# Kernel tuning notes

Hardware: AMD Instinct MI355X
Metric: run time of the kernel (lower is better)

The kernel has to match this reference:

```python
import jax, jax.numpy as jnp
from jax import lax

D_MODEL = 1024
BATCH = 1
SEQ = 16384
DEPTH = 4

GRID_W = 64
CTX_LEN = 256
N_MIXERS = 4
CTX_READERS = (0, 2)
N_PER_MIXER = tuple((DEPTH - k + N_MIXERS - 1) // N_MIXERS for k in range(N_MIXERS))
N_MOD = 9
D_FF = 2816
EPS = 1e-6
Q_BLOCK = 128
MLA_HEADS = 8
MLA_Q_LORA = 384
MLA_KV_LORA = 256
MLA_NOPE = 128
MLA_ROPE = 64
MLA_V = 128
MLA_SCALE = (MLA_NOPE + MLA_ROPE) ** -0.5
ROPE_BASE = 10000.0
ROPE_PAIRS_PER_AXIS = MLA_ROPE // 4
POOL_WINDOWS = (2, 4, 8, 16)
POOL_GROUPS = 4
POOL_GROUP = D_MODEL // POOL_GROUPS
NA_HEADS = 16
NA_HEAD_DIM = D_MODEL // NA_HEADS
NA_ROWS = 8
NA_COLS = 16
NA_SCALE = NA_HEAD_DIM ** -0.5
CONV_WIDTH = 3


def rms_norm(x):
    xf = x.astype(jnp.float32)
    return (xf * lax.rsqrt(jnp.mean(xf * xf, axis=-1, keepdims=True) + EPS)).astype(x.dtype)


def modulate(x, shift, scale):
    return rms_norm(x) * (1 + scale) + shift


def ada_params(cond, w, b):
    m = jax.nn.silu(cond) @ w + b
    return jnp.split(m[:, None, :], N_MOD, axis=-1)


def swiglu(h, w_in, w_out):
    g, u = jnp.split(h @ w_in, 2, axis=-1)
    return (jax.nn.silu(g) * u) @ w_out


def axial_rope_angles(T):
    t = jnp.arange(T)
    row = (t // GRID_W).astype(jnp.float32)
    col = (t % GRID_W).astype(jnp.float32)
    freqs = ROPE_BASE ** (-jnp.arange(ROPE_PAIRS_PER_AXIS, dtype=jnp.float32) / ROPE_PAIRS_PER_AXIS)
    return jnp.concatenate([row[:, None] * freqs, col[:, None] * freqs], axis=-1)


def rope_2d(x, ang):
    shape = (1, ang.shape[0]) + (1,) * (x.ndim - 3) + (ang.shape[1],)
    cos = jnp.cos(ang).reshape(shape)
    sin = jnp.sin(ang).reshape(shape)
    xp = x.astype(jnp.float32).reshape(x.shape[:-1] + (-1, 2))
    x0, x1 = xp[..., 0], xp[..., 1]
    out = jnp.stack([x0 * cos - x1 * sin, x0 * sin + x1 * cos], axis=-1)
    return out.reshape(x.shape).astype(x.dtype)


def mla_attention(qn, qr, kn, kr, v):
    B, T, H, _ = qn.shape
    blk = min(Q_BLOCK, T)
    nb = T // blk

    def to_blocks(a):
        return jnp.moveaxis(a.reshape((B, nb, blk) + a.shape[2:]), 1, 0)

    def one_block(qs):
        qn_b, qr_b = qs
        s = (jnp.einsum('bqhd,bkhd->bhqk', qn_b, kn) + jnp.einsum('bqhr,bkr->bhqk', qr_b, kr)) * MLA_SCALE
        p = jax.nn.softmax(s.astype(jnp.float32), axis=-1).astype(v.dtype)
        return jnp.einsum('bhqk,bkhd->bqhd', p, v)

    o = lax.map(one_block, (to_blocks(qn), to_blocks(qr)))
    return jnp.moveaxis(o, 0, 1).reshape(B, T, H * MLA_V)


def mla_mixer(hx, hc, ang, ctx_out, w_dq, g_dq, w_uq, w_dkv, g_dkv, w_uk, w_uv, g_qn, g_qr, g_kn, g_kr, w_o):
    def queries(h):
        cq = rms_norm(h @ w_dq) * g_dq
        q = jnp.einsum('btr,rhd->bthd', cq, w_uq)
        return rms_norm(q[..., :MLA_NOPE]) * g_qn, rms_norm(q[..., MLA_NOPE:]) * g_qr

    def keys_values(h):
        kv = h @ w_dkv
        ckv = rms_norm(kv[..., :MLA_KV_LORA]) * g_dkv
        kn = rms_norm(jnp.einsum('btr,rhd->bthd', ckv, w_uk)) * g_kn
        kr = rms_norm(kv[..., MLA_KV_LORA:]) * g_kr
        v = jnp.einsum('btr,rhd->bthd', ckv, w_uv)
        return kn, kr, v

    qn, qr = queries(hx)
    qr = rope_2d(qr, ang)
    kn, kr, v = keys_values(hx)
    kr = rope_2d(kr, ang)
    kn_c, kr_c, v_c = keys_values(hc)
    o = mla_attention(qn, qr,
                      jnp.concatenate([kn_c, kn], axis=1),
                      jnp.concatenate([kr_c, kr], axis=1),
                      jnp.concatenate([v_c, v], axis=1))
    yx = o @ w_o
    yc = None
    if ctx_out:
        qn_c, qr_c = queries(hc)
        yc = mla_attention(qn_c, qr_c, kn_c, kr_c, v_c) @ w_o
    return yx, yc


def pool_mixer(h, w_pool, scale):
    B, T, D = h.shape
    hg = h.reshape(B, T, POOL_GROUPS, POOL_GROUP)
    hf = hg.astype(jnp.float32)
    cs = jnp.concatenate([jnp.zeros((B, 1, POOL_GROUPS, POOL_GROUP), jnp.float32), jnp.cumsum(hf, axis=1)], axis=1)
    t = jnp.arange(T)[:, None]
    half = jnp.array(POOL_WINDOWS, dtype=jnp.int32)[None, :] // 2
    lo = jnp.clip(t - half, 0, T)
    hi = jnp.clip(t + half, 0, T)
    g_idx = jnp.arange(POOL_GROUPS)
    win_sum = cs[:, hi, g_idx] - cs[:, lo, g_idx]
    mean = win_sum / (hi - lo).astype(jnp.float32)[None, :, :, None]
    y = (mean - hf).astype(h.dtype)
    return jnp.einsum('btgc,gcd->btgd', y, w_pool).reshape(B, T, D) * scale


def dense_attention(q, k, v, scale):
    s = jnp.einsum('bqhd,bkhd->bhqk', q, k) * scale
    p = jax.nn.softmax(s.astype(jnp.float32), axis=-1).astype(v.dtype)
    return jnp.einsum('bhqk,bkhd->bqhd', p, v)


def na_mixer(hx, hc, ctx_out, w_qkv, g_q, g_k, rpb, w_o):
    B, S, D = hx.shape
    rows = S // GRID_W
    kr_win = min(NA_ROWS, rows)
    w = w_qkv.reshape(D, 3, NA_HEADS, NA_HEAD_DIM)
    pl = jnp.einsum('btd,dnhe->btnhe', hx, w)
    q = rms_norm(pl[:, :, 0]) * g_q
    k = rms_norm(pl[:, :, 1]) * g_k
    v = pl[:, :, 2]
    pc = jnp.einsum('btd,dnhe->btnhe', hc, w[:, 1:])
    k_c = rms_norm(pc[:, :, 0]) * g_k
    v_c = pc[:, :, 1]

    qg = q.reshape(B, rows, GRID_W, NA_HEADS, NA_HEAD_DIM)
    kg = k.reshape(B, rows, GRID_W, NA_HEADS, NA_HEAD_DIM)
    vg = v.reshape(B, rows, GRID_W, NA_HEADS, NA_HEAD_DIM)
    cols = jnp.arange(GRID_W)
    col_start = jnp.clip(cols - NA_COLS // 2, 0, GRID_W - NA_COLS)
    col_idx = col_start[:, None] + jnp.arange(NA_COLS)[None, :]
    dc_idx = col_idx - cols[:, None] + (NA_COLS - 1)
    n_loc = kr_win * NA_COLS

    def one_row(r):
        rs = jnp.clip(r - kr_win // 2, 0, rows - kr_win)
        q_r = lax.dynamic_index_in_dim(qg, r, axis=1, keepdims=False)
        k_sel = lax.dynamic_slice_in_dim(kg, rs, kr_win, axis=1)[:, :, col_idx]
        v_sel = lax.dynamic_slice_in_dim(vg, rs, kr_win, axis=1)[:, :, col_idx]
        dr_idx = rs + jnp.arange(kr_win) - r + (NA_ROWS - 1)
        bias = rpb[:, dr_idx[:, None, None], dc_idx[None, :, :]].transpose(0, 2, 1, 3)
        s_loc = jnp.einsum('bqhd,biqjhd->bhqij', q_r, k_sel) * NA_SCALE + bias
        s_ctx = jnp.einsum('bqhd,bkhd->bhqk', q_r, k_c) * NA_SCALE
        s = jnp.concatenate([s_loc.reshape(B, NA_HEADS, GRID_W, n_loc), s_ctx], axis=-1)
        p = jax.nn.softmax(s.astype(jnp.float32), axis=-1).astype(v.dtype)
        p_loc = p[..., :n_loc].reshape(B, NA_HEADS, GRID_W, kr_win, NA_COLS)
        return (jnp.einsum('bhqij,biqjhd->bqhd', p_loc, v_sel)
                + jnp.einsum('bhqk,bkhd->bqhd', p[..., n_loc:], v_c))

    o = lax.map(one_row, jnp.arange(rows))
    yx = jnp.moveaxis(o, 0, 1).reshape(B, S, D) @ w_o
    yc = None
    if ctx_out:
        q_c = rms_norm(jnp.einsum('btd,dhe->bthe', hc, w[:, 0])) * g_q
        yc = dense_attention(q_c, k_c, v_c, NA_SCALE).reshape(hc.shape) @ w_o
    return yx, yc


def conv_mixer(h, w_in, w_conv, w_out):
    b_gate, c_gate, u = jnp.split(h @ w_in, 3, axis=-1)
    z = lax.conv_general_dilated(c_gate * u, w_conv[:, None, :], window_strides=(1,),
                                 padding=((CONV_WIDTH // 2, CONV_WIDTH // 2),),
                                 dimension_numbers=('NWC', 'WIO', 'NWC'),
                                 feature_group_count=h.shape[-1])
    return (b_gate * z) @ w_out


def setup_inputs(seed: int = 0) -> dict:
    key = jax.random.key(seed)
    ks = iter(jax.random.split(key, 40))
    D = D_MODEL
    nA, nB, nC, nD = N_PER_MIXER

    def nrm(shape, scale):
        return scale * jax.random.normal(next(ks), shape, jnp.float32)

    def gain(shape):
        return 1.0 + 0.02 * jax.random.normal(next(ks), shape, jnp.float32)

    return {
        "x": nrm((BATCH, SEQ, D), 1.0),
        "c": nrm((BATCH, D), 1.0),
        "ctx": nrm((BATCH, CTX_LEN, D), 1.0),
        "c_ctx": nrm((D,), 1.0),
        "mod_w": nrm((DEPTH, D, N_MOD * D), 0.5 * D ** -0.5),
        "mod_b": nrm((DEPTH, N_MOD * D), 0.01),
        "ffn_w_in": nrm((DEPTH, 2, D, 2 * D_FF), D ** -0.5),
        "ffn_w_out": nrm((DEPTH, 2, D_FF, D), D_FF ** -0.5),
        "mla_w_dq": nrm((nA, D, MLA_Q_LORA), D ** -0.5),
        "mla_g_dq": gain((nA, MLA_Q_LORA)),
        "mla_w_uq": nrm((nA, MLA_Q_LORA, MLA_HEADS, MLA_NOPE + MLA_ROPE), MLA_Q_LORA ** -0.5),
        "mla_w_dkv": nrm((nA, D, MLA_KV_LORA + MLA_ROPE), D ** -0.5),
        "mla_g_dkv": gain((nA, MLA_KV_LORA)),
        "mla_w_uk": nrm((nA, MLA_KV_LORA, MLA_HEADS, MLA_NOPE), MLA_KV_LORA ** -0.5),
        "mla_w_uv": nrm((nA, MLA_KV_LORA, MLA_HEADS, MLA_V), MLA_KV_LORA ** -0.5),
        "mla_g_qn": gain((nA, MLA_NOPE)),
        "mla_g_qr": gain((nA, MLA_ROPE)),
        "mla_g_kn": gain((nA, MLA_NOPE)),
        "mla_g_kr": gain((nA, MLA_ROPE)),
        "mla_w_o": nrm((nA, MLA_HEADS * MLA_V, D), (MLA_HEADS * MLA_V) ** -0.5),
        "pool_w": nrm((nB, POOL_GROUPS, POOL_GROUP, POOL_GROUP), POOL_GROUP ** -0.5),
        "pool_scale": 1.0 + 0.1 * jax.random.normal(next(ks), (nB, D), jnp.float32),
        "na_w_qkv": nrm((nC, D, 3 * NA_HEADS * NA_HEAD_DIM), D ** -0.5),
        "na_g_q": gain((nC, NA_HEAD_DIM)),
        "na_g_k": gain((nC, NA_HEAD_DIM)),
        "na_rpb": nrm((nC, NA_HEADS, 2 * NA_ROWS - 1, 2 * NA_COLS - 1), 0.1),
        "na_w_o": nrm((nC, NA_HEADS * NA_HEAD_DIM, D), (NA_HEADS * NA_HEAD_DIM) ** -0.5),
        "conv_w_in": nrm((nD, D, 3 * D), D ** -0.5),
        "conv_w": nrm((nD, CONV_WIDTH, D), CONV_WIDTH ** -0.5),
        "conv_w_out": nrm((nD, D, D), D ** -0.5),
    }


def reference(x, c, ctx, c_ctx, mod_w, mod_b, ffn_w_in, ffn_w_out,
              mla_w_dq, mla_g_dq, mla_w_uq, mla_w_dkv, mla_g_dkv, mla_w_uk, mla_w_uv,
              mla_g_qn, mla_g_qr, mla_g_kn, mla_g_kr, mla_w_o,
              pool_w, pool_scale,
              na_w_qkv, na_g_q, na_g_k, na_rpb, na_w_o,
              conv_w_in, conv_w, conv_w_out):
    B, S, _ = x.shape
    ang = axial_rope_angles(S)
    h_ctx = ctx
    for i in range(DEPTH):
        kind = i % N_MIXERS
        j = i // N_MIXERS
        reads_ctx = kind in CTX_READERS
        ctx_after = any((l % N_MIXERS) in CTX_READERS for l in range(i + 1, DEPTH))
        ctx_live = reads_ctx or ctx_after
        mx = ada_params(c, mod_w[i], mod_b[i])
        x = x + 0.5 * mx[2] * swiglu(modulate(x, mx[0], mx[1]), ffn_w_in[i, 0], ffn_w_out[i, 0])
        hx = modulate(x, mx[3], mx[4])
        hc = None
        if ctx_live:
# ... rest of the reference not shown
```

## Files before the change

### kernel.hip

```cpp
#include <hip/hip_runtime.h>
#include <hip/hip_cooperative_groups.h>
#include <cstdio>
#include <cstdint>
namespace cg = cooperative_groups;
__device__ __forceinline__ int opaque_tid() { int t = (int)threadIdx.x; asm volatile("" : "+v"(t)); return t; }
#define LAS __attribute__((address_space(3)))
#define XB_TMO      128
#define XB_XCNT(j)  (256  + 64 * (j))
#define XB_XSUB(j)  (1280 + 64 * (j))
#define XB_XGEN(j)  (2304 + 64 * (j))
#define XB_TOP      3328
#define XB_TOPGEN   3392
#define XCD_BAR_WORDS 3456
#define XB_SPIN_CAP (1u << 18)

__device__ __forceinline__ unsigned xb_ld(unsigned* p)              { return __hip_atomic_load(p, __ATOMIC_RELAXED, __HIP_MEMORY_SCOPE_AGENT); }
__device__ __forceinline__ unsigned xb_add(unsigned* p, unsigned v) { return __hip_atomic_fetch_add(p, v, __ATOMIC_RELAXED, __HIP_MEMORY_SCOPE_AGENT); }
__device__ __forceinline__ unsigned xb_xcc_id() { return (unsigned)__builtin_amdgcn_s_getreg((3 << 11) | 20) & 0xFu; }
#define XB_SPIN(cond, bar) do { unsigned _sp = 0; while (cond) { __builtin_amdgcn_s_sleep(1); \
    if ((++_sp & 255u) == 0u) { if (xb_ld(&(bar)[XB_TMO])) break; if (_sp > XB_SPIN_CAP) { atomicAdd(&(bar)[XB_TMO], 1u); break; } } } } while (0)

struct XcdBarrier {
    unsigned* bar; unsigned x;
    volatile LAS unsigned* st;
// ... 283 lines not shown
};
struct EpiResid {
    static constexpr bool PERM = true, AFTER_DRAIN = false;
    const float* xin; float* xout; const float* gate; float coef; int row_base; int out_row_off; int in_row_off;
    __device__ __forceinline__ void operator()(const f32x4 (&acc)[2][2][4][2], const Unit& u, int wr, int wc, int fr, int fq) const {
        const int row0 = row_base + u.pm * 256 + wr * 64 + fr, col0 = u.pn * 256 + wc * 32 + 8 * fq;
        f32x4 gv[2][2];
#pragma unroll
        for (int bj = 0; bj < 2; ++bj)
#pragma unroll
            for (int n = 0; n < 2; ++n) gv[bj][n] = *(const f32x4*)(gate + col0 + bj * 128 + 4 * n) * coef;
#pragma unroll
        for (int ai = 0; ai < 2; ++ai)
#pragma unroll
            for (int m = 0; m < 4; ++m) { const int row = row0 + ai * 128 + m * 16;
                const float* xi = xin + (size_t)(row - in_row_off) * D + col0; float* xo = xout + (size_t)(row - out_row_off) * D + col0;
#pragma unroll
                for (int bj = 0; bj < 2; ++bj)
#pragma unroll
                    for (int n = 0; n < 2; ++n) { const f32x4 xv = *(const f32x4*)(xi + bj * 128 + 4 * n);
                        *(f32x4*)(xo + bj * 128 + 4 * n) = xv + gv[bj][n] * acc[ai][bj][m][n]; } }
    }
};
struct EpiNaQK {
    static constexpr bool PERM = true, AFTER_DRAIN = false;
    bf16_t* QN; bf16_t* KN; const float* g_q; const float* g_k; float qscale;
    __device__ __forceinline__ void operator()(const f32x4 (&acc)[2][2][4][2], const Unit& u, int wr, int wc, int fr, int fq) const {
        const int hh = u.pn * 4 + wc; const bool isq = hh < 16; const int h = hh & 15;
        const float* g = isq ? g_q : g_k; const float sc = isq ? qscale : 1.f;
        bf16_t* outb = (isq ? QN : KN) + (size_t)h * MT * 64;
        f32x4 gv[2][2];
#pragma unroll
        for (int bj = 0; bj < 2; ++bj)
#pragma unroll
            for (int n = 0; n < 2; ++n) gv[bj][n] = *(const f32x4*)(g + 32 * bj + 8 * fq + 4 * n) * sc;
        const int row0 = u.pm * 256 + wr * 64 + fr;
#pragma unroll
        for (int ai = 0; ai < 2; ++ai)
#pragma unroll
            for (int m = 0; m < 4; ++m) { const int row = row0 + ai * 128 + m * 16;
                float ss = 0.f;
#pragma unroll
                for (int bj = 0; bj < 2; ++bj)
#pragma unroll
                    for (int n = 0; n < 2; ++n) { const f32x4 v = acc[ai][bj][m][n]; ss += (v[0] * v[0] + v[1] * v[1]) + (v[2] * v[2] + v[3] * v[3]); }
                ss += __shfl_xor(ss, 16); ss += __shfl_xor(ss, 32);
                const float rinv = rsqrtf(ss * (1.f / 64.f) + EPS);
#pragma unroll
                for (int bj = 0; bj < 2; ++bj) { const f32x4 v0 = acc[ai][bj][m][0] * gv[bj][0] * rinv, v1 = acc[ai][bj][m][1] * gv[bj][1] * rinv;
                    u32x4 w; w.x = pk2(v0[0], v0[1]); w.y = pk2(v0[2], v0[3]); w.z = pk2(v1[0], v1[1]); w.w = pk2(v1[2], v1[3]);
                    *(u32x4*)(outb + (size_t)row * 64 + 32 * bj + 8 * fq) = w; } }
    }
};
template <class Epi>
__device__ __forceinline__ void run_gemm(LAS unsigned char* lds, const bf16_t* A, const bf16_t* Bt, int M, int N, int K, const Epi& E, int rot) {
    pg8::Gemm g{A, Bt, M, N, K}; pg8::StaticOrder S; S.init(M, N, (int)gridDim.x, (int)((blockIdx.x + (unsigned)rot) % gridDim.x));
    pg8::gemm_phase<Epi, pg8::StaticOrder, true, true>(lds, g, S, E);
}

template <int K>
__device__ __forceinline__ void ctx_resid(LAS unsigned char* lds, const bf16_t* __restrict__ A, const bf16_t* __restrict__ Bt, const float* Xin, float* X,
                                          const float* __restrict__ gate, float coef) {
    const int tid = opaque_tid(), wave = tid >> 6, lane = tid & 63, fr = lane & 15, fq = lane >> 4;
    LAS float* part = (LAS float*)lds;
    constexpr int kw = K / 8;
    for (int p = blockIdx.x; p < 256; p += gridDim.x) {
        const int rb = p >> 4, cb = p & 15;
        f32x4 acc[4];
#pragma unroll
        for (int j = 0; j < 4; ++j) acc[j] = (f32x4){0.f, 0.f, 0.f, 0.f};
        const bf16_t* ap = A + (size_t)(16 * rb + fr) * K + wave * kw + 8 * fq;
        const bf16_t* bp = Bt + (size_t)(64 * cb + fr) * K + wave * kw + 8 * fq;
        const int erow = tid >> 5, ecol = (tid & 31) * 2; const size_t xo = (size_t)(16 * rb + erow) * D + 64 * cb + ecol;
        f32v2 xv = *(const f32v2*)(Xin + xo); const f32v2 gvv = *(const f32v2*)(gate + 64 * cb + ecol);
#pragma unroll
        for (int k = 0; k < kw; k += 32) {
            const bf16x8 a = *(const bf16x8*)(ap + k);
#pragma unroll
            for (int j = 0; j < 4; ++j) { const bf16x8 b = *(const bf16x8*)(bp + (size_t)(16 * j) * K + k); acc[j] = __builtin_amdgcn_mfma_f32_16x16x32_bf16(b, a, acc[j], 0, 0, 0); }
        }
#pragma unroll
        for (int j = 0; j < 4; ++j) *(LAS f32x4*)(part + (wave * 16 + fr) * 64 + 16 * j + 4 * fq) = acc[j];
        __syncthreads();
        { float s0 = 0.f, s1 = 0.f;
#pragma unroll
            for (int w = 0; w < 8; ++w) { const f32v2 v = *(const LAS f32v2*)(part + (w * 16 + erow) * 64 + ecol); s0 += v.x; s1 += v.y; }
            xv.x += coef * gvv.x * s0; xv.y += coef * gvv.y * s1; *(f32v2*)(X + xo) = xv; }
        __syncthreads();
    }
}

__device__ __forceinline__ void tr_item(const float* __restrict__ W, int ldw, int k0, int sc0, bf16_t* __restrict__ WT, int ldt, int dr0, int dc0,
                                        const float* __restrict__ scale, LAS float* scr, int lane) {
#pragma unroll 16
    for (int i = 0; i < 32; ++i) { const int kk = 2 * i + (lane >> 5); scr[kk * 33 + (lane & 31)] = W[(size_t)(k0 + kk) * ldw + sc0 + (lane & 31)]; }
    LDS_WAIT();
    const int c = lane & 7;
#pragma unroll
    for (int j = 0; j < 4; ++j) { const int n = (lane >> 3) + 8 * j; const LAS float* s = scr + (8 * c) * 33 + n;
        const float sc = scale ? scale[dr0 + n] : 1.f;
        u32x4 o; o.x = pk2(s[0 * 33] * sc, s[1 * 33] * sc); o.y = pk2(s[2 * 33] * sc, s[3 * 33] * sc); o.z = pk2(s[4 * 33] * sc, s[5 * 33] * sc); o.w = pk2(s[6 * 33] * sc, s[7 * 33] * sc);
        *(u32x4*)(WT + (size_t)(dr0 + n) * ldt + dc0 + k0 + 8 * c) = o; }
    LDS_WAIT();
}
struct ConvCtx { long base; int gw, ngw, lane; LAS float* scr; };
__device__ __forceinline__ void conv_job(ConvCtx& c, const float* W, int ldw, int K, int sc0, int ncols, bf16_t* WT, int ldt, int dr0, int dc0, const float* scale, int mode) {
    const int nblk = ncols / 32; const long n_items = (long)(K / 64) * nblk;
    long rem = ((long)c.gw - c.base) % c.ngw; if (rem < 0) rem += c.ngw;
    for (long g = c.base + rem; g < c.base + n_items; g += c.ngw) {
        const int it = (int)(g - c.base), kb = it / nblk, nb = it % nblk, n0 = 32 * nb;
        int src_col = sc0 + n0;
        if (mode == 1) { const int pn = n0 >> 8, bj = (n0 >> 7) & 1, j0 = n0 & 127; src_col = bj * DFF + 128 * pn + j0; }
        if (mode == 2) { const int pn = n0 >> 8, bj = (n0 >> 7) & 1, wcc = (n0 >> 5) & 3; src_col = sc0 + (pn * 4 + wcc) * 64 + 32 * bj; }
        tr_item(W, ldw, 64 * kb, src_col, WT, ldt, dr0 + n0, dc0, scale, c.scr, c.lane);
    }
    c.base += n_items;
}

__device__ __forceinline__ void norm_phase(const float* __restrict__ Xc, const float* __restrict__ Xl, bf16_t* __restrict__ H, const float* __restrict__ modL, int i_shift, int i_scale, int row_begin) {
    const int tid_ = opaque_tid(), lane = tid_ & 63, gw = blockIdx.x * NWAVE + (tid_ >> 6), ngw = gridDim.x * NWAVE;
    for (int row = row_begin + gw; row < MT; row += ngw) {
        const float* mp = modL + (row >= CTX ? 9216 : 0);
        const f32x4* xr = (const f32x4*)(row >= CTX ? Xl + (size_t)(row - CTX) * D : Xc + (size_t)row * D) + lane;
        f32x4 v[4]; float ss = 0.f;
#pragma unroll
        for (int j = 0; j < 4; ++j) { v[j] = xr[64 * j]; ss += (v[j].x * v[j].x + v[j].y * v[j].y) + (v[j].z * v[j].z + v[j].w * v[j].w); }
        const float rinv = rsqrtf(wave_sum(ss) * (1.f / D) + EPS);
        u32x2* o = (u32x2*)(H + (size_t)row * D) + lane;
#pragma unroll
        for (int j = 0; j < 4; ++j) {
            const f32x4 sh = *((const f32x4*)(mp + i_shift * D) + lane + 64 * j), sc = *((const f32x4*)(mp + i_scale * D) + lane + 64 * j);
            const f32x4 h = v[j] * rinv * (sc + 1.f) + sh;
            u32x2 w; w.x = pk2(h.x, h.y); w.y = pk2(h.z, h.w); o[64 * j] = w; }
    }
}

__device__ __forceinline__ float rope_elem(float val, float oth, int e, int t) {
    if (t < 0) return val;
    const int p = e >> 1, fi = p & 15;
    const float freq = __builtin_amdgcn_exp2f(-(float)fi * (13.287712379549449f / 16.f));
    const float pos = (p < 16) ? (float)(t >> 6) : (float)(t & 63);
    const float rev = pos * freq * 0.15915494309189535f, fr_ = rev - floorf(rev);
    const float sn = __builtin_amdgcn_sinf(fr_), cs = __builtin_amdgcn_cosf(fr_);
    return (e & 1) ? (oth * sn + val * cs) : (val * cs - oth * sn);
}

__device__ __forceinline__ void mla_na_phase(const bf16_t* __restrict__ R, bf16_t* __restrict__ CQN, bf16_t* __restrict__ CKVN, bf16_t* __restrict__ KF,
                                             const float* __restrict__ g_dq, const float* __restrict__ g_dkv, const float* __restrict__ g_kr) {
    const int tid_ = opaque_tid(), lane = tid_ & 63, gw = blockIdx.x * NWAVE + (tid_ >> 6), ngw = gridDim.x * NWAVE;
    for (int rowa = gw; rowa < MT; rowa += 2 * ngw) {
        int rows[2] = {rowa, min(rowa + ngw, MT - 1)};
        unsigned q[2][3]; u32x2 kv[2]; float kr[2], ss[2], sk[2], sr[2];
#pragma unroll
        for (int u = 0; u < 2; ++u) { const bf16_t* r = R + (size_t)rows[u] * 768;
#pragma unroll
            for (int j = 0; j < 3; ++j) q[u][j] = *((const unsigned*)r + lane + 64 * j);
            kv[u] = *((const u32x2*)(r + 384) + lane); kr[u] = bf1(r[640 + lane]); }
#pragma unroll
        for (int u = 0; u < 2; ++u) { float s_ = 0.f;
#pragma unroll
            for (int j = 0; j < 3; ++j) { const float a = bf_lo(q[u][j]), b = bf_hi(q[u][j]); s_ += a * a + b * b; }
            ss[u] = s_;
            const float k0 = bf_lo(kv[u].x), k1 = bf_hi(kv[u].x), k2 = bf_lo(kv[u].y), k3 = bf_hi(kv[u].y);
            sk[u] = k0 * k0 + k1 * k1 + k2 * k2 + k3 * k3; sr[u] = kr[u] * kr[u]; }
#pragma unroll
// ... 36 lines not shown
            *((unsigned*)(KF + ((size_t)h * MT + row) * 192) + lane) = pk2(c * r3 * gk0, d * r3 * gk1);
        }
    }
}
__device__ __forceinline__ void na_norm_phase(const bf16_t* __restrict__ R, bf16_t* __restrict__ QN, bf16_t* __restrict__ KN,
                                              const float* __restrict__ g_q, const float* __restrict__ g_k, float qscale) {
    const int tid_ = opaque_tid(), lane = tid_ & 63, gw = blockIdx.x * NWAVE + (tid_ >> 6), ngw = gridDim.x * NWAVE;
    const int e0 = 8 * (lane & 7);
    for (int row = gw; row < MT; row += ngw) {
#pragma unroll
        for (int j = 0; j < 4; ++j) {
            const u32x4 v = *((const u32x4*)(R + (size_t)row * 2048 + j * 512) + lane);
            float f[8] = {bf_lo(v.x), bf_hi(v.x), bf_lo(v.y), bf_hi(v.y), bf_lo(v.z), bf_hi(v.z), bf_lo(v.w), bf_hi(v.w)};
            float ss = 0.f;
#pragma unroll
            for (int i = 0; i < 8; ++i) ss += f[i] * f[i];
            ss += __shfl_xor(ss, 1); ss += __shfl_xor(ss, 2); ss += __shfl_xor(ss, 4);
            const float rinv = rsqrtf(ss * (1.f / 64.f) + EPS);
            const int seg = j * 8 + (lane >> 3);
            const bool isq = seg < 16; const int h = seg & 15;
            const float* g = isq ? g_q : g_k; const float sc = isq ? rinv * qscale : rinv;
            u32x4 w; w.x = pk2(f[0] * sc * g[e0], f[1] * sc * g[e0 + 1]); w.y = pk2(f[2] * sc * g[e0 + 2], f[3] * sc * g[e0 + 3]);
            w.z = pk2(f[4] * sc * g[e0 + 4], f[5] * sc * g[e0 + 5]); w.w = pk2(f[6] * sc * g[e0 + 6], f[7] * sc * g[e0 + 7]);
            *(u32x4*)((isq ? QN : KN) + ((size_t)h * MT + row) * 64 + e0) = w;
        }
    }
}
template <int G>
__device__ __forceinline__ void pool_group(const bf16_t* __restrict__ H, bf16_t* __restrict__ Y) {
    constexpr int HALF = 1 << G, W = 2 * HALF;
    const long n = (long)MT * 32, stride = (long)gridDim.x * NTHR;
    for (long idx = (long)blockIdx.x * NTHR + opaque_tid(); idx < n; idx += stride) {
        const int row = (int)(idx >> 5), ch = G * 32 + (int)(idx & 31);
        const int base = row >= CTX ? CTX : 0, T = row >= CTX ? SEQ : CTX, ts = row - base;
        const int lo = max(ts - HALF, 0), hi = min(ts + HALF, T);
        u32x4 v[W];
#pragma unroll
        for (int j = 0; j < W; ++j) { const int r = min(max(ts - HALF + j, 0), T - 1); v[j] = *((const u32x4*)(H + (size_t)(base + r) * D) + ch); }
        const u32x4 c = *((const u32x4*)(H + (size_t)row * D) + ch);
        float s[8] = {0, 0, 0, 0, 0, 0, 0, 0};
#pragma unroll
        for (int j = 0; j < W; ++j) { const int r = ts - HALF + j; const float wgt = (r >= lo && r < hi) ? 1.f : 0.f;
            s[0] += wgt * bf_lo(v[j].x); s[1] += wgt * bf_hi(v[j].x); s[2] += wgt * bf_lo(v[j].y); s[3] += wgt * bf_hi(v[j].y);
            s[4] += wgt * bf_lo(v[j].z); s[5] += wgt * bf_hi(v[j].z); s[6] += wgt * bf_lo(v[j].w); s[7] += wgt * bf_hi(v[j].w); }
        const float inv = 1.f / (float)(hi - lo);
        u32x4 w; w.x = pk2(s[0] * inv - bf_lo(c.x), s[1] * inv - bf_hi(c.x)); w.y = pk2(s[2] * inv - bf_lo(c.y), s[3] * inv - bf_hi(c.y));
        w.z = pk2(s[4] * inv - bf_lo(c.z), s[5] * inv - bf_hi(c.z)); w.w = pk2(s[6] * inv - bf_lo(c.w), s[7] * inv - bf_hi(c.w));
        *((u32x4*)(Y + (size_t)row * D) + ch) = w;
    }
}
__device__ __forceinline__ void pool_phase(const bf16_t* __restrict__ H, bf16_t* __restrict__ Y) {
    pool_group<0>(H, Y); pool_group<1>(H, Y); pool_group<2>(H, Y); pool_group<3>(H, Y);
}
__device__ __forceinline__ void conv_phase(const bf16_t* __restrict__ R, bf16_t* __restrict__ G, const float* __restrict__ cw) {
    const long n = (long)MT * 128, stride = (long)gridDim.x * NTHR;
    for (long idx = (long)CTX * 128 + (long)blockIdx.x * NTHR + opaque_tid(); idx < n; idx += stride) {
        const int row = (int)(idx >> 7), ch = (int)(idx & 127);
        const int lo = row >= CTX ? CTX : 0, hi = row >= CTX ? MT : CTX;
        float z[8] = {0, 0, 0, 0, 0, 0, 0, 0};
#pragma unroll
        for (int k = 0; k < 3; ++k) { const int r = row + k - 1;
            if (r >= lo && r < hi) {
                const u32x4 c = *((const u32x4*)(R + (size_t)r * 3072 + 1024) + ch), u = *((const u32x4*)(R + (size_t)r * 3072 + 2048) + ch);
                const f32x4 w0 = *((const f32x4*)(cw + k * D) + 2 * ch), w1 = *((const f32x4*)(cw + k * D) + 2 * ch + 1);
                z[0] += w0.x * bf_lo(c.x) * bf_lo(u.x); z[1] += w0.y * bf_hi(c.x) * bf_hi(u.x); z[2] += w0.z * bf_lo(c.y) * bf_lo(u.y); z[3] += w0.w * bf_hi(c.y) * bf_hi(u.y);
                z[4] += w1.x * bf_lo(c.z) * bf_lo(u.z); z[5] += w1.y * bf_hi(c.z) * bf_hi(u.z); z[6] += w1.z * bf_lo(c.w) * bf_lo(u.w); z[7] += w1.w * bf_hi(c.w) * bf_hi(u.w); } }
        const u32x4 b = *((const u32x4*)(R + (size_t)row * 3072) + ch);
        u32x4 w; w.x = pk2(z[0] * bf_lo(b.x), z[1] * bf_hi(b.x)); w.y = pk2(z[2] * bf_lo(b.y), z[3] * bf_hi(b.y));
        w.z = pk2(z[4] * bf_lo(b.z), z[5] * bf_hi(b.z)); w.w = pk2(z[6] * bf_lo(b.w), z[7] * bf_hi(b.w));
        *((u32x4*)(G + (size_t)row * D) + ch) = w;
    }
}

template <int DQK, int DV, bool NA>
__device__ __forceinline__ void attn_phase(LAS unsigned char* lds, const bf16_t* __restrict__ Q, const bf16_t* __restrict__ Kf, const bf16_t* __restrict__ VT,
                                           bf16_t* __restrict__ O, const float* __restrict__ rpb, int H, bool with_ctx) {
    constexpr int KSTR = (DQK + 8) * 2, VSTR = (64 + 8) * 2, KBUF = 64 * KSTR, VBUF = DV * VSTR;
    constexpr int KCH = DQK / 8, NKL = 64 * KCH / NTHR, NVL = DV * 8 / NTHR, NKS = DQK / 16, NDV = DV / 32;
    constexpr int RPB_OFF = 2 * KBUF + 2 * VBUF;
    const int tid = opaque_tid(), wave = tid >> 6, lane = tid & 63, r = lane & 31, hh = lane >> 5;
    LAS float* rpbL = (LAS float*)(lds + RPB_OFF);
    const int nbig = 64 * H, nunits = with_ctx ? 65 * H : 64 * H;
    for (int u = blockIdx.x; u < nunits; u += gridDim.x) {
        int head, qb;
        if (u < nbig) { const int b = u & 255, rnd = u >> 8, xcd = b & 7, slot = b >> 3; head = xcd + 8 * (rnd >> 1); qb = 1 + (rnd & 1) * 32 + slot; }
        else { head = u - nbig; qb = 0; }
        int nloc = 0, rlo = 0, NT;
        if (!NA) NT = (qb == 0) ? 4 : 260;
        else { if (qb > 0) { const int r0 = 4 * (qb - 1); rlo = min(max(r0 - 4, 0), 248); const int rhi = min(max(r0 - 1, 0), 248) + 7; nloc = rhi - rlo + 1; } NT = nloc + 4; }
#define TILE_ROW0(t) (!NA ? 64 * (t) : ((t) < nloc ? CTX + 64 * (rlo + (t)) : 64 * ((t) - nloc)))
        const int qrow = 256 * qb + 32 * wave + r;
        const int rq = 4 * (qb - 1) + (wave >> 1), cq = 32 * (wave & 1) + r;
        const int rs = min(max(rq - 4, 0), 248), cs = min(max(cq - 8, 0), 48);
        bf16x8 qf[NKS];
#pragma unroll
        for (int ks = 0; ks < NKS; ++ks) qf[ks] = *(const bf16x8*)(Q + ((size_t)head * MT + qrow) * DQK + 16 * ks + 8 * hh);
        u32x4 kreg[NKL], vreg[NVL];
#define ATT_LOAD(t) do { const int row0_ = TILE_ROW0(t); \
        _Pragma("unroll") for (int i = 0; i < NKL; ++i) { const int c_ = tid + NTHR * i, kr_ = c_ / KCH, kc_ = c_ % KCH; kreg[i] = *(const u32x4*)(Kf + ((size_t)head * MT + row0_ + kr_) * DQK + kc_ * 8); } \
        _Pragma("unroll") for (int i = 0; i < NVL; ++i) { const int c_ = tid + NTHR * i, vr_ = c_ >> 3, vc_ = c_ & 7; vreg[i] = *(const u32x4*)(VT + (size_t)(head * DV + vr_) * MT + row0_ + vc_ * 8); } } while (0)
#define ATT_STORE(buf) do { \
        _Pragma("unroll") for (int i = 0; i < NKL; ++i) { const int c_ = tid + NTHR * i, kr_ = c_ / KCH, kc_ = c_ % KCH; *(LAS u32x4*)(lds + (buf) * KBUF + kr_ * KSTR + kc_ * 16) = kreg[i]; } \
        _Pragma("unroll") for (int i = 0; i < NVL; ++i) { const int c_ = tid + NTHR * i, vr_ = c_ >> 3, vc_ = c_ & 7; *(LAS u32x4*)(lds + 2 * KBUF + (buf) * VBUF + vr_ * VSTR + vc_ * 16) = vreg[i]; } } while (0)
        ATT_LOAD(0); ATT_STORE(0);
        if (NA) { for (int i = tid; i < 15 * 31; i += NTHR) rpbL[i] = rpb[head * (15 * 31) + i] * LOG2E; }
        __syncthreads();
        float mrun = -INFINITY, lsum = 0.f;
        f32x16 o[NDV];
#pragma unroll
        for (int d = 0; d < NDV; ++d)
#pragma unroll
            for (int i = 0; i < 16; ++i) o[d][i] = 0.f;
        for (int t = 0; t < NT; ++t) {
            const int cur = t & 1;
            if (t + 1 < NT) ATT_LOAD(t + 1);
            bool active = true; int rr = 0; const bool local = NA && (t < nloc);
            if (local) { rr = rlo + t; active = (rr >= rs) && (rr < rs + 8); }
            if (active) {
                f32x16 s[2];
#pragma unroll
// ... 174 lines not shown
    }
}

struct Args { const float* in[30]; float* out; unsigned char* ws; int ph_lo, ph_hi; };

typedef const __attribute__((address_space(4))) Args* ArgsP;
__device__ __forceinline__ ArgsP get_args() { ArgsP p = (ArgsP)__builtin_amdgcn_kernarg_segment_ptr(); asm volatile("" : "+s"(p)); return p; }
#define WSP(T, off) ((T*)(ws + (off)))

#define PHASE_BEGIN if (ph >= lo && ph < hi) { ArgsP ap = get_args(); unsigned char* ws = ap->ws; (void)ws;
#define PHASE_END   if (ph + 1 < hi) xcd_barrier(bar); } ++ph;
#define P_X WSP(float, WS_X)
#define P_H WSP(bf16_t, WS_H)
#define P_BIG WSP(bf16_t, WS_BIG)
#define P_MIX WSP(bf16_t, WS_MIX)
#define P_QF WSP(bf16_t, WS_QF)
#define P_KF WSP(bf16_t, WS_KF)
#define P_VT WSP(bf16_t, WS_VT)
#define P_MODL (WSP(float, WS_MOD) + (size_t)L * 2 * 9216)
template <int L>
__device__ __forceinline__ void layer_body(const XcdBarrier& bar, LAS unsigned char* lds, int& ph, const int lo, const int hi) {
    constexpr bool CTX_A = (L <= 2);
    constexpr bool CTX_B = (L <= 1);
    constexpr int RB_A = CTX_A ? 0 : CTX, M_A = CTX_A ? MT : SEQ;
    constexpr int RB_B = CTX_B ? 0 : CTX, M_B = CTX_B ? MT : SEQ;
    PHASE_BEGIN for (int rep = 0; rep < REP_NORM; ++rep) norm_phase((L == 0) ? ap->in[2] : P_X, (L == 0) ? ap->in[0] : P_X + (size_t)CTX * D, P_H, P_MODL, 0, 1, RB_A); PHASE_END
    PHASE_BEGIN for (int rep = 0; rep < REP_FFNIN; ++rep) { EpiSwiglu E{P_BIG, DFF, RB_A}; run_gemm(lds, P_H + (size_t)RB_A * D, WSP(bf16_t, WS_WIN) + (size_t)(2 * L) * 5632 * 1024, M_A, 2 * DFF, D, E, 0); } PHASE_END
    PHASE_BEGIN {
        const bf16_t* W = WSP(bf16_t, WS_WOUT) + (size_t)(2 * L) * 1024 * 2816;
        for (int rep = 1; rep < REP_FFNOUT; ++rep) { EpiResid E{P_X, WSP(float, WS_QF), P_MODL + 9216 + 2 * D, 0.5f, CTX, CTX, 0}; run_gemm(lds, P_BIG + (size_t)CTX * DFF, W, SEQ, D, DFF, E, 0); }
        { EpiResid E{(L == 0) ? ap->in[0] : P_X, P_X, P_MODL + 9216 + 2 * D, 0.5f, CTX, 0, (L == 0) ? CTX : 0}; run_gemm(lds, P_BIG + (size_t)CTX * DFF, W, SEQ, D, DFF, E, 0); }
        if (CTX_A) ctx_resid<DFF>(lds, P_BIG, W, (L == 0) ? ap->in[2] : P_X, P_X, P_MODL + 2 * D, 0.5f);
    } PHASE_END
    PHASE_BEGIN for (int rep = 0; rep < REP_NORM; ++rep) norm_phase(P_X, P_X + (size_t)CTX * D, P_H, P_MODL, 3, 4, RB_A); PHASE_END
    if (L == 0) {
        PHASE_BEGIN { EpiStore E{WSP(bf16_t, WS_DQKV), 768, 0}; run_gemm(lds, P_H, WSP(bf16_t, WS_MLA_DQKV), MT, 768, D, E, 0); } PHASE_END
        PHASE_BEGIN mla_na_phase(WSP(bf16_t, WS_DQKV), WSP(bf16_t, WS_CQN), WSP(bf16_t, WS_CKVN), P_KF, ap->in[9], ap->in[12], ap->in[18]); PHASE_END
        PHASE_BEGIN {
            { EpiStore E{P_BIG, 1536, 0}; run_gemm(lds, WSP(bf16_t, WS_CQN), WSP(bf16_t, WS_MLA_UQ), MT, 1536, 384, E, 0); }
            { EpiStore E{P_BIG + (size_t)MT * 1536, 1024, 0}; run_gemm(lds, WSP(bf16_t, WS_CKVN), WSP(bf16_t, WS_MLA_UK), MT, 1024, 256, E, 134); }
            { EpiStore E{P_VT, MT, 0}; run_gemm(lds, WSP(bf16_t, WS_MLA_UVT), WSP(bf16_t, WS_CKVN), 1024, MT, 256, E, 138); }
        } PHASE_END
        PHASE_BEGIN mla_nb_phase(P_BIG, P_BIG + (size_t)MT * 1536, P_QF, P_KF, ap->in[15], ap->in[16], ap->in[17], 0.07216878364870322f * LOG2E); PHASE_END
        PHASE_BEGIN attn_mla_phase(lds, P_QF, P_KF, P_VT, P_MIX); PHASE_END
    } else if (L == 1) {
        PHASE_BEGIN pool_phase(P_H, P_MIX); PHASE_END
    } else if (L == 2) {
        PHASE_BEGIN {
            { EpiNaQK E{P_QF, P_KF, ap->in[23], ap->in[24], 0.125f * LOG2E}; run_gemm(lds, P_H, WSP(bf16_t, WS_NA_QK), MT, 2048, D, E, 0); }
            { EpiStore E{P_VT, MT, 0}; run_gemm(lds, WSP(bf16_t, WS_NA_VT), P_H, 1024, MT, D, E, 8); }
        } PHASE_END
        PHASE_BEGIN attn_phase<64, 64, true>(lds, P_QF, P_KF, P_VT, P_MIX, ap->in[25], 16, false); PHASE_END
    } else {
        PHASE_BEGIN { EpiStore E{P_BIG, 3072, CTX}; run_gemm(lds, P_H + (size_t)CTX * D, WSP(bf16_t, WS_CV_IN), SEQ, 3072, D, E, 0); } PHASE_END
        PHASE_BEGIN conv_phase(P_BIG, P_MIX, ap->in[28]); PHASE_END
    }
    PHASE_BEGIN {
        const size_t wo_off = (L == 0) ? WS_MLA_O : (L == 1) ? WS_POOL : (L == 2) ? WS_NA_O : WS_CV_OUT;
        { EpiResid E{P_X, P_X, P_MODL + 9216 + 5 * D, 1.0f, CTX, 0, 0}; run_gemm(lds, P_MIX + (size_t)CTX * D, WSP(bf16_t, wo_off), SEQ, D, D, E, 0); }
        if (CTX_B) ctx_resid<D>(lds, P_MIX, WSP(bf16_t, wo_off), P_X, P_X, P_MODL + 5 * D, 1.0f);
    } PHASE_END
    PHASE_BEGIN for (int rep = 0; rep < REP_NORM; ++rep) norm_phase(P_X, P_X + (size_t)CTX * D, P_H, P_MODL, 6, 7, RB_B); PHASE_END
    PHASE_BEGIN for (int rep = 0; rep < REP_FFNIN; ++rep) { EpiSwiglu E{P_BIG, DFF, RB_B}; run_gemm(lds, P_H + (size_t)RB_B * D, WSP(bf16_t, WS_WIN) + (size_t)(2 * L + 1) * 5632 * 1024, M_B, 2 * DFF, D, E, 0); } PHASE_END
    PHASE_BEGIN {
        const bf16_t* W = WSP(bf16_t, WS_WOUT) + (size_t)(2 * L + 1) * 1024 * 2816;
        { EpiResid E{P_X, (L == 3) ? ap->out : P_X, P_MODL + 9216 + 8 * D, 0.5f, CTX, (L == 3) ? CTX : 0, 0}; run_gemm(lds, P_BIG + (size_t)CTX * DFF, W, SEQ, D, DFF, E, 0); }
        if (CTX_B) ctx_resid<DFF>(lds, P_BIG, W, P_X, P_X, P_MODL + 8 * D, 0.5f);
    } if (L < 3 && ph + 1 < hi) xcd_barrier(bar); } ++ph;
}
__global__ void __launch_bounds__(NTHR, 2) fwd_megakernel(Args args_unused) {
    extern __shared__ __attribute__((aligned(16))) unsigned char lds_raw[];
    LAS unsigned char* lds = (LAS unsigned char*)lds_raw;
    cg::grid_group grid = cg::this_grid();
    int lo, hi; unsigned* barw; { ArgsP ap0 = get_args(); lo = ap0->ph_lo; hi = ap0->ph_hi; barw = (unsigned*)(ap0->ws + WS_BAR); }
    if (lo > hi) grid.sync();
    volatile LAS unsigned* bst = (volatile LAS unsigned*)(lds + 131072);
    if (threadIdx.x < 4) bst[threadIdx.x] = 0u;
    __syncthreads();
    const XcdBarrier bar = xcd_barrier_post(barw, bst);
    int ph = 0;

    PHASE_BEGIN
    for (int rep = 0; rep < REP_P0; ++rep) {
        const int tid = opaque_tid(), lane = tid & 63, wave = tid >> 6;
        bf16_t* WIN = WSP(bf16_t, WS_WIN); bf16_t* WOUT = WSP(bf16_t, WS_WOUT); bf16_t* W_DQKV = WSP(bf16_t, WS_MLA_DQKV); bf16_t* W_POOL = WSP(bf16_t, WS_POOL);
        float* MODP = WSP(float, WS_MODP);
        ConvCtx c; c.base = 0; c.gw = blockIdx.x * NWAVE + wave; c.ngw = gridDim.x * NWAVE; c.lane = lane; c.scr = (LAS float*)(lds + wave * 16384);
        for (int lf = 0; lf < 8; ++lf) {
            conv_job(c, ap->in[6] + (size_t)lf * 1024 * 5632, 5632, 1024, 0, 5632, WIN + (size_t)lf * 5632 * 1024, 1024, 0, 0, nullptr, 1);
            conv_job(c, ap->in[7] + (size_t)lf * 2816 * 1024, 1024, 2816, 0, 1024, WOUT + (size_t)lf * 1024 * 2816, 2816, 0, 0, nullptr, 0);
        }
        conv_job(c, ap->in[8], 384, 1024, 0, 384, W_DQKV, 1024, 0, 0, nullptr, 0);
        conv_job(c, ap->in[11], 320, 1024, 0, 320, W_DQKV, 1024, 384, 0, nullptr, 0);
        conv_job(c, ap->in[10], 1536, 384, 0, 1536, WSP(bf16_t, WS_MLA_UQ), 384, 0, 0, nullptr, 0);
        conv_job(c, ap->in[13], 1024, 256, 0, 1024, WSP(bf16_t, WS_MLA_UK), 256, 0, 0, nullptr, 0);
        conv_job(c, ap->in[14], 1024, 256, 0, 1024, WSP(bf16_t, WS_MLA_UVT), 256, 0, 0, nullptr, 0);
        conv_job(c, ap->in[19], 1024, 1024, 0, 1024, WSP(bf16_t, WS_MLA_O), 1024, 0, 0, nullptr, 0);
        for (int g = 0; g < 4; ++g) conv_job(c, ap->in[20] + (size_t)g * 65536, 256, 256, 0, 256, W_POOL, 1024, g * 256, g * 256, ap->in[21], 0);
        conv_job(c, ap->in[22], 3072, 1024, 0, 2048, WSP(bf16_t, WS_NA_QK), 1024, 0, 0, nullptr, 2);
        conv_job(c, ap->in[22], 3072, 1024, 2048, 1024, WSP(bf16_t, WS_NA_VT), 1024, 0, 0, nullptr, 0);
        conv_job(c, ap->in[26], 1024, 1024, 0, 1024, WSP(bf16_t, WS_NA_O), 1024, 0, 0, nullptr, 0);
        conv_job(c, ap->in[27], 3072, 1024, 0, 3072, WSP(bf16_t, WS_CV_IN), 1024, 0, 0, nullptr, 0);
        conv_job(c, ap->in[29], 1024, 1024, 0, 1024, WSP(bf16_t, WS_CV_OUT), 1024, 0, 0, nullptr, 0);
        const long gt = (long)blockIdx.x * NTHR + tid, nt = (long)gridDim.x * NTHR;
        for (long i = gt; i < 64 * 128; i += nt) *((u32x4*)(W_DQKV + (size_t)704 * 1024) + i) = (u32x4){0u, 0u, 0u, 0u};
        for (long i = gt; i < 1024 * 128; i += nt) { const int row = (int)(i >> 7), ch = (int)(i & 127); if ((row >> 8) != (ch >> 5)) *((u32x4*)(W_POOL + (size_t)row * 1024) + ch) = (u32x4){0u, 0u, 0u, 0u}; }
        const float* mw = ap->in[4]; const float* cctx = ap->in[3]; const float* clat = ap->in[1];
        for (int it = blockIdx.x; it < 4 * 9 * 32; it += gridDim.x) {
            const int l = it / 288, jb = (it % 288) / 32, kc = it % 32, j = jb * 1024 + 2 * tid;
            const float* w = mw + ((size_t)l * 1024 + kc * 32) * 9216 + j;
            float a0 = 0.f, a1 = 0.f, b0 = 0.f, b1 = 0.f;
#pragma unroll 8
            for (int k = 0; k < 32; ++k) { const f32v2 wv = *(const f32v2*)(w + (size_t)k * 9216);
                const float cc = cctx[kc * 32 + k], cl = clat[kc * 32 + k];
                const float sc = cc / (1.f + __expf(-cc)), sl = cl / (1.f + __expf(-cl));
                a0 += sc * wv.x; a1 += sc * wv.y; b0 += sl * wv.x; b1 += sl * wv.y; }
            float* p = MODP + ((size_t)(l * 32 + kc) * 2) * 9216 + j;
            *(f32v2*)p = (f32v2){a0, a1}; *(f32v2*)(p + 9216) = (f32v2){b0, b1};
        }
    }
    PHASE_END
    PHASE_BEGIN
    {
        const int tid = opaque_tid();
        const float* MODP = WSP(float, WS_MODP); float* MOD = WSP(float, WS_MOD); const float* mb = ap->in[5];
        const long gt = (long)blockIdx.x * NTHR + tid, nt = (long)gridDim.x * NTHR;
        for (long i = gt; i < 4 * 2 * 9216; i += nt) { const int l = (int)(i / 18432), s = (int)((i / 9216) & 1), j = (int)(i % 9216);
            float a = mb[l * 9216 + j];
#pragma unroll
            for (int kc = 0; kc < 32; ++kc) a += MODP[((size_t)(l * 32 + kc) * 2 + s) * 9216 + j];
            MOD[i] = a; }
    }
    PHASE_END

    layer_body<0>(bar, lds, ph, lo, hi);
    layer_body<1>(bar, lds, ph, lo, hi);
    layer_body<2>(bar, lds, ph, lo, hi);
    layer_body<3>(bar, lds, ph, lo, hi);
}

extern "C" void kernel_launch(void* const* d_in, const int* in_sizes, int n_in, void* d_out, int out_size, void* d_ws, size_t ws_size, hipStream_t stream) {
    static int grid_blocks = 0;
    if (grid_blocks == 0) {
        if (n_in != 30 || out_size != SEQ * D || ws_size < WS_END) { fprintf(stderr, "kernel_launch: unexpected shapes (n_in %d out %d ws %zu need %zu)\n", n_in, out_size, ws_size, (size_t)WS_END); grid_blocks = -1; return; }
        int dev = 0, cus = 0, per_cu = 0;
        hipGetDevice(&dev);
        hipDeviceGetAttribute(&cus, hipDeviceAttributeMultiprocessorCount, dev);
        if (hipFuncSetAttribute((const void*)fwd_megakernel, hipFuncAttributeMaxDynamicSharedMemorySize, LDS_BYTES) != hipSuccess) { fprintf(stderr, "kernel_launch: hipFuncSetAttribute failed\n"); grid_blocks = -1; return; }
        if (hipOccupancyMaxActiveBlocksPerMultiprocessor(&per_cu, (const void*)fwd_megakernel, NTHR, LDS_BYTES) != hipSuccess || per_cu < 1) { fprintf(stderr, "kernel_launch: occupancy query failed (%d)\n", per_cu); per_cu = 1; (void)hipGetLastError(); }
        grid_blocks = cus * 1;
        (void)per_cu;
    }
    if (grid_blocks < 0) return;
    if (hipMemsetAsync((unsigned char*)d_ws + WS_BAR, 0, (size_t)XCD_BAR_WORDS * 4, stream) != hipSuccess) { fprintf(stderr, "kernel_launch: memset of the barrier words failed\n"); return; }
    Args a{};
    for (int i = 0; i < 30; ++i) a.in[i] = (const float*)d_in[i];
    a.out = (float*)d_out; a.ws = (unsigned char*)d_ws; a.ph_lo = 0; a.ph_hi = 1 << 20;
    void* kargs[] = {&a};
    hipError_t e = hipLaunchCooperativeKernel((const void*)fwd_megakernel, dim3(grid_blocks), dim3(NTHR), kargs, LDS_BYTES, stream);
    if (e != hipSuccess) fprintf(stderr, "kernel_launch: cooperative launch failed: %s (grid %d)\n", hipGetErrorString(e), grid_blocks);
}
```

Before: 4.859 ms.

## Fuse conv gate product into GEMM epilogue and reduce adaLN modulation in-block

The conv mixer's input projection is split into two GEMMs. The first multiplies the interleaved c and u column pairs in its epilogue and stores only their product (D wide instead of 2D), and the second stores the gate b. To support this, the weight pre-transpose gains a new interleaving mode. The conv phase then reads one bf16 tensor per tap instead of two, which cuts memory traffic for the 3072-wide intermediate. Separately, the adaLN modulation matvec now reduces across waves in LDS and adds the bias within the block, which removes the MODP partial buffer and one grid-wide phase barrier, at the cost of extra __syncthreads per work item and lower lane utilisation.

Measured after the change: 4.849 ms. No clear change (-0.2%).

```diff
diff --git a/kernel.hip b/kernel.hip
--- a/kernel.hip
+++ b/kernel.hip
@@ -359,6 +359,20 @@
                     *(u32x4*)(outb + (size_t)row * 64 + 32 * bj + 8 * fq) = w; } }
     }
 };
+struct EpiMulPair {
+    static constexpr bool PERM = true, AFTER_DRAIN = false;
+    bf16_t* O; int ldc; int row_base;
+    __device__ __forceinline__ void operator()(const f32x4 (&acc)[2][2][4][2], const Unit& u, int wr, int wc, int fr, int fq) const {
+        const int row0 = row_base + u.pm * 256 + wr * 64 + fr, col0 = u.pn * 128 + wc * 32 + 8 * fq;
+#pragma unroll
+        for (int ai = 0; ai < 2; ++ai)
+#pragma unroll
+            for (int m = 0; m < 4; ++m) { bf16_t* rowp = O + (size_t)(row0 + ai * 128 + m * 16) * ldc + col0;
+                const f32x4 p0 = acc[ai][0][m][0] * acc[ai][1][m][0], p1 = acc[ai][0][m][1] * acc[ai][1][m][1];
+                u32x4 w; w.x = pk2(p0[0], p0[1]); w.y = pk2(p0[2], p0[3]); w.z = pk2(p1[0], p1[1]); w.w = pk2(p1[2], p1[3]);
+                *(u32x4*)rowp = w; }
+    }
+};
 template <class Epi>
 __device__ __forceinline__ void run_gemm(LAS unsigned char* lds, const bf16_t* A, const bf16_t* Bt, int M, int N, int K, const Epi& E, int rot) {
     pg8::Gemm g{A, Bt, M, N, K}; pg8::StaticOrder S; S.init(M, N, (int)gridDim.x, (int)((blockIdx.x + (unsigned)rot) % gridDim.x));
@@ -418,6 +432,7 @@
         const int it = (int)(g - c.base), kb = it / nblk, nb = it % nblk, n0 = 32 * nb;
         int src_col = sc0 + n0;
         if (mode == 1) { const int pn = n0 >> 8, bj = (n0 >> 7) & 1, j0 = n0 & 127; src_col = bj * DFF + 128 * pn + j0; }
+        if (mode == 3) { const int pn = n0 >> 8, bj = (n0 >> 7) & 1, j0 = n0 & 127; src_col = sc0 + bj * 1024 + 128 * pn + j0; }
         if (mode == 2) { const int pn = n0 >> 8, bj = (n0 >> 7) & 1, wcc = (n0 >> 5) & 3; src_col = sc0 + (pn * 4 + wcc) * 64 + 32 * bj; }
         tr_item(W, ldw, 64 * kb, src_col, WT, ldt, dr0 + n0, dc0, scale, c.scr, c.lane);
     }
@@ -560,20 +575,19 @@
 __device__ __forceinline__ void pool_phase(const bf16_t* __restrict__ H, bf16_t* __restrict__ Y) {
     pool_group<0>(H, Y); pool_group<1>(H, Y); pool_group<2>(H, Y); pool_group<3>(H, Y);
 }
-__device__ __forceinline__ void conv_phase(const bf16_t* __restrict__ R, bf16_t* __restrict__ G, const float* __restrict__ cw) {
+__device__ __forceinline__ void conv_phase(const bf16_t* __restrict__ CU, const bf16_t* __restrict__ Bg, bf16_t* __restrict__ G, const float* __restrict__ cw) {
     const long n = (long)MT * 128, stride = (long)gridDim.x * NTHR;
     for (long idx = (long)CTX * 128 + (long)blockIdx.x * NTHR + opaque_tid(); idx < n; idx += stride) {
         const int row = (int)(idx >> 7), ch = (int)(idx & 127);
-        const int lo = row >= CTX ? CTX : 0, hi = row >= CTX ? MT : CTX;
         float z[8] = {0, 0, 0, 0, 0, 0, 0, 0};
 #pragma unroll
         for (int k = 0; k < 3; ++k) { const int r = row + k - 1;
-            if (r >= lo && r < hi) {
-                const u32x4 c = *((const u32x4*)(R + (size_t)r * 3072 + 1024) + ch), u = *((const u32x4*)(R + (size_t)r * 3072 + 2048) + ch);
+            if (r >= CTX && r < MT) {
+                const u32x4 c = *((const u32x4*)(CU + (size_t)r * D) + ch);
                 const f32x4 w0 = *((const f32x4*)(cw + k * D) + 2 * ch), w1 = *((const f32x4*)(cw + k * D) + 2 * ch + 1);
-                z[0] += w0.x * bf_lo(c.x) * bf_lo(u.x); z[1] += w0.y * bf_hi(c.x) * bf_hi(u.x); z[2] += w0.z * bf_lo(c.y) * bf_lo(u.y); z[3] += w0.w * bf_hi(c.y) * bf_hi(u.y);
-                z[4] += w1.x * bf_lo(c.z) * bf_lo(u.z); z[5] += w1.y * bf_hi(c.z) * bf_hi(u.z); z[6] += w1.z * bf_lo(c.w) * bf_lo(u.w); z[7] += w1.w * bf_hi(c.w) * bf_hi(u.w); } }
-        const u32x4 b = *((const u32x4*)(R + (size_t)row * 3072) + ch);
+                z[0] += w0.x * bf_lo(c.x); z[1] += w0.y * bf_hi(c.x); z[2] += w0.z * bf_lo(c.y); z[3] += w0.w * bf_hi(c.y);
+                z[4] += w1.x * bf_lo(c.z); z[5] += w1.y * bf_hi(c.z); z[6] += w1.z * bf_lo(c.w); z[7] += w1.w * bf_hi(c.w); } }
+        const u32x4 b = *((const u32x4*)(Bg + (size_t)row * D) + ch);
         u32x4 w; w.x = pk2(z[0] * bf_lo(b.x), z[1] * bf_hi(b.x)); w.y = pk2(z[2] * bf_lo(b.y), z[3] * bf_hi(b.y));
         w.z = pk2(z[4] * bf_lo(b.z), z[5] * bf_hi(b.z)); w.w = pk2(z[6] * bf_lo(b.w), z[7] * bf_hi(b.w));
         *((u32x4*)(G + (size_t)row * D) + ch) = w;
@@ -854,8 +868,11 @@
         } PHASE_END
         PHASE_BEGIN attn_phase<64, 64, true>(lds, P_QF, P_KF, P_VT, P_MIX, ap->in[25], 16, false); PHASE_END
     } else {
-        PHASE_BEGIN { EpiStore E{P_BIG, 3072, CTX}; run_gemm(lds, P_H + (size_t)CTX * D, WSP(bf16_t, WS_CV_IN), SEQ, 3072, D, E, 0); } PHASE_END
-        PHASE_BEGIN conv_phase(P_BIG, P_MIX, ap->in[28]); PHASE_END
+        PHASE_BEGIN {
+            { EpiMulPair E{P_BIG, D, CTX}; run_gemm(lds, P_H + (size_t)CTX * D, WSP(bf16_t, WS_CV_IN), SEQ, 2048, D, E, 0); }
+            { EpiStore E{P_BIG + (size_t)MT * D, D, CTX}; run_gemm(lds, P_H + (size_t)CTX * D, WSP(bf16_t, WS_CV_IN) + (size_t)2048 * D, SEQ, D, D, E, 0); }
+        } PHASE_END
+        PHASE_BEGIN conv_phase(P_BIG, P_BIG + (size_t)MT * D, P_MIX, ap->in[28]); PHASE_END
     }
     PHASE_BEGIN {
         const size_t wo_off = (L == 0) ? WS_MLA_O : (L == 1) ? WS_POOL : (L == 2) ? WS_NA_O : WS_CV_OUT;
@@ -886,7 +903,6 @@
     for (int rep = 0; rep < REP_P0; ++rep) {
         const int tid = opaque_tid(), lane = tid & 63, wave = tid >> 6;
         bf16_t* WIN = WSP(bf16_t, WS_WIN); bf16_t* WOUT = WSP(bf16_t, WS_WOUT); bf16_t* W_DQKV = WSP(bf16_t, WS_MLA_DQKV); bf16_t* W_POOL = WSP(bf16_t, WS_POOL);
-        float* MODP = WSP(float, WS_MODP);
         ConvCtx c; c.base = 0; c.gw = blockIdx.x * NWAVE + wave; c.ngw = gridDim.x * NWAVE; c.lane = lane; c.scr = (LAS float*)(lds + wave * 16384);
         for (int lf = 0; lf < 8; ++lf) {
             conv_job(c, ap->in[6] + (size_t)lf * 1024 * 5632, 5632, 1024, 0, 5632, WIN + (size_t)lf * 5632 * 1024, 1024, 0, 0, nullptr, 1);
@@ -902,36 +918,33 @@
         conv_job(c, ap->in[22], 3072, 1024, 0, 2048, WSP(bf16_t, WS_NA_QK), 1024, 0, 0, nullptr, 2);
         conv_job(c, ap->in[22], 3072, 1024, 2048, 1024, WSP(bf16_t, WS_NA_VT), 1024, 0, 0, nullptr, 0);
         conv_job(c, ap->in[26], 1024, 1024, 0, 1024, WSP(bf16_t, WS_NA_O), 1024, 0, 0, nullptr, 0);
-        conv_job(c, ap->in[27], 3072, 1024, 0, 3072, WSP(bf16_t, WS_CV_IN), 1024, 0, 0, nullptr, 0);
+        conv_job(c, ap->in[27], 3072, 1024, 1024, 2048, WSP(bf16_t, WS_CV_IN), 1024, 0, 0, nullptr, 3);
+        conv_job(c, ap->in[27], 3072, 1024, 0, 1024, WSP(bf16_t, WS_CV_IN), 1024, 2048, 0, nullptr, 0);
         conv_job(c, ap->in[29], 1024, 1024, 0, 1024, WSP(bf16_t, WS_CV_OUT), 1024, 0, 0, nullptr, 0);
         const long gt = (long)blockIdx.x * NTHR + tid, nt = (long)gridDim.x * NTHR;
         for (long i = gt; i < 64 * 128; i += nt) *((u32x4*)(W_DQKV + (size_t)704 * 1024) + i) = (u32x4){0u, 0u, 0u, 0u};
         for (long i = gt; i < 1024 * 128; i += nt) { const int row = (int)(i >> 7), ch = (int)(i & 127); if ((row >> 8) != (ch >> 5)) *((u32x4*)(W_POOL + (size_t)row * 1024) + ch) = (u32x4){0u, 0u, 0u, 0u}; }
-        const float* mw = ap->in[4]; const float* cctx = ap->in[3]; const float* clat = ap->in[1];
-        for (int it = blockIdx.x; it < 4 * 9 * 32; it += gridDim.x) {
-            const int l = it / 288, jb = (it % 288) / 32, kc = it % 32, j = jb * 1024 + 2 * tid;
-            const float* w = mw + ((size_t)l * 1024 + kc * 32) * 9216 + j;
-            float a0 = 0.f, a1 = 0.f, b0 = 0.f, b1 = 0.f;
+        const float* mw = ap->in[4]; const float* cctx = ap->in[3]; const float* clat = ap->in[1]; const float* mb = ap->in[5]; float* MOD = WSP(float, WS_MOD);
+        for (int it = blockIdx.x; it < 256; it += gridDim.x) {
+            const int l = it >> 6, col0 = (it & 63) * 144, k0 = 128 * wave;
+            f32x4 ac = (f32x4){0.f, 0.f, 0.f, 0.f}, al = (f32x4){0.f, 0.f, 0.f, 0.f};
+            if (lane < 36) {
+                const float* w = mw + ((size_t)l * 1024 + k0) * 9216 + col0 + 4 * lane;
 #pragma unroll 8
-            for (int k = 0; k < 32; ++k) { const f32v2 wv = *(const f32v2*)(w + (size_t)k * 9216);
-                const float cc = cctx[kc * 32 + k], cl = clat[kc * 32 + k];
-                const float sc = cc / (1.f + __expf(-cc)), sl = cl / (1.f + __expf(-cl));
-                a0 += sc * wv.x; a1 += sc * wv.y; b0 += sl * wv.x; b1 += sl * wv.y; }
-            float* p = MODP + ((size_t)(l * 32 + kc) * 2) * 9216 + j;
-            *(f32v2*)p = (f32v2){a0, a1}; *(f32v2*)(p + 9216) = (f32v2){b0, b1};
+                for (int k = 0; k < 128; ++k) { const f32x4 wv = *(const f32x4*)(w + (size_t)k * 9216);
+                    const float cc = cctx[k0 + k], cl = clat[k0 + k];
+                    const float sc = cc / (1.f + __expf(-cc)), sl = cl / (1.f + __expf(-cl));
+                    ac += wv * sc; al += wv * sl; }
+                LAS float* pp = (LAS float*)(lds + wave * 16384 + 12288);
+                *(LAS f32x4*)(pp + 4 * lane) = ac; *(LAS f32x4*)(pp + 144 + 4 * lane) = al;
+            }
+            __syncthreads();
+            if (tid < 288) { const int sidx = tid / 144, c = tid % 144; float a = mb[l * 9216 + col0 + c];
+#pragma unroll
+                for (int w8 = 0; w8 < 8; ++w8) a += *(const LAS float*)(lds + w8 * 16384 + 12288 + (sidx * 144 + c) * 4);
+                MOD[((size_t)l * 2 + sidx) * 9216 + col0 + c] = a; }
+            __syncthreads();
         }
-    }
-    PHASE_END
-    PHASE_BEGIN
-    {
-        const int tid = opaque_tid();
-        const float* MODP = WSP(float, WS_MODP); float* MOD = WSP(float, WS_MOD); const float* mb = ap->in[5];
-        const long gt = (long)blockIdx.x * NTHR + tid, nt = (long)gridDim.x * NTHR;
-        for (long i = gt; i < 4 * 2 * 9216; i += nt) { const int l = (int)(i / 18432), s = (int)((i / 9216) & 1), j = (int)(i % 9216);
-            float a = mb[l * 9216 + j];
-#pragma unroll
-            for (int kc = 0; kc < 32; ++kc) a += MODP[((size_t)(l * 32 + kc) * 2 + s) * 9216 + j];
-            MOD[i] = a; }
     }
     PHASE_END
 
```
